# Optimization experiments

Hardware: AMD Instinct MI355X
Metric: run time of the kernel (lower is better)

The kernel has to match this reference:

```python
import math
import jax
import jax.numpy as jnp
from jax import lax
import numpy as np

D_MODEL = 1024
BATCH = 4
SEQ = 4096
DEPTH = 2

GRID_W = 64
CTX_LEN = 256
HEAD_DIM = 64
ATT_HEADS = 6
ATT_KV_HEADS = 2
ATT_W = ATT_HEADS * HEAD_DIM
ATT_KV_W = ATT_KV_HEADS * HEAD_DIM
ATT_WINDOW = 128
ATT_BLOCK = 128
ROPE_THETA = 10000.0
ROPE_FREQS = HEAD_DIM // 4
RWKV_HEADS = 4
RWKV_W = RWKV_HEADS * HEAD_DIM
RWKV_LORA = 64
RWKV_SHIFT_W = 3 * RWKV_W + 4 * RWKV_LORA
RWKV_GN_EPS = 64e-5
SSM_HEADS = 6
SSM_W = SSM_HEADS * HEAD_DIM
SSM_STATE = 128
SSM_GROUPS = 2
SSM_CONV = 3
SSM_CHUNK = 128
SSM_CONV_W = SSM_W + 2 * SSM_GROUPS * SSM_STATE
SSM_NORM_EPS = 1e-5
MIX_W = ATT_W + RWKV_W + SSM_W
IN_SIZES = (ATT_W, ATT_KV_W, ATT_KV_W, ATT_W, RWKV_SHIFT_W, RWKV_W, SSM_W, SSM_CONV_W, 2 * SSM_HEADS)
N_IN = sum(IN_SIZES)
NORM_EPS = 1e-6


def split_cols(h, sizes):
    return jnp.split(h, [int(i) for i in np.cumsum(sizes)[:-1]], axis=-1)


def to_heads(t):
    return t.reshape(t.shape[:-1] + (-1, HEAD_DIM))


def flip_time(ts):
    return tuple(jnp.flip(t, axis=1) for t in ts)


def rms_norm(x, w, eps=NORM_EPS):
    xf = x.astype(jnp.float32)
    y = xf * lax.rsqrt(jnp.mean(xf * xf, axis=-1, keepdims=True) + eps)
    return (y * w.astype(jnp.float32)).astype(x.dtype)


def axial_rope_tables(rows, dtype):
    row = jnp.repeat(jnp.arange(rows), GRID_W)
    col = jnp.tile(jnp.arange(GRID_W), rows)
    pos = jnp.stack([row, col], axis=-1).astype(jnp.float32)
    inv = ROPE_THETA ** (-jnp.arange(ROPE_FREQS, dtype=jnp.float32) / ROPE_FREQS)
    ang = pos[:, :, None] * inv
    return jnp.cos(ang).astype(dtype), jnp.sin(ang).astype(dtype)


def apply_axial_rope(u, cos, sin):
    shp = u.shape
    u = u.reshape(shp[:-1] + (2, 2, ROPE_FREQS))
    u0, u1 = u[..., 0, :], u[..., 1, :]
    cs, sn = cos[None, :, None], sin[None, :, None]
    return jnp.stack([u0 * cs - u1 * sn, u0 * sn + u1 * cs], axis=-2).reshape(shp)


def centred_shift(u, mu):
    prev = jnp.pad(u[:, :-1], ((0, 0), (1, 0), (0, 0)))
    nxt = jnp.pad(u[:, 1:], ((0, 0), (0, 1), (0, 0)))
    return u + mu[0] * (prev - u) + mu[1] * (nxt - u)


def centred_dwconv(u, w, b):
    k = w.shape[0]
    y = lax.conv_general_dilated(u, w[:, None, :], window_strides=(1,), padding=[(k // 2, k // 2)],
                                 dimension_numbers=('NWC', 'WIO', 'NWC'), feature_group_count=u.shape[-1])
    return y + b


def sink_softmax(logits, sink):
    sink_col = jnp.broadcast_to(sink.astype(jnp.float32).reshape(ATT_KV_HEADS, -1, 1, 1), logits.shape[:-1] + (1,))
    return jax.nn.softmax(jnp.concatenate([logits, sink_col], axis=-1), axis=-1)[..., :-1]


def windowed_attention(q, k, v, k_c, v_c, sink):
    bsz, t = q.shape[:2]
    nb = t // ATT_BLOCK
    span = 3 * ATT_BLOCK
    qb = q.reshape(bsz, nb, ATT_BLOCK, ATT_KV_HEADS, -1, HEAD_DIM)

    def band(u):
        up = jnp.pad(u, ((0, 0), (ATT_BLOCK, ATT_BLOCK), (0, 0), (0, 0)))
        up = up.reshape(bsz, nb + 2, ATT_BLOCK, ATT_KV_HEADS, HEAD_DIM)
        return jnp.concatenate([up[:, :-2], up[:, 1:-1], up[:, 2:]], axis=2)

    kb, vb = band(k), band(v)
    scale = HEAD_DIM ** -0.5
    s_loc = jnp.einsum('bnqhgd,bnshd->bnhgqs', qb, kb).astype(jnp.float32) * scale
    s_ctx = jnp.einsum('bnqhgd,bchd->bnhgqc', qb, k_c).astype(jnp.float32) * scale
    qi = jnp.arange(ATT_BLOCK)[:, None]
    kj = jnp.arange(span)[None, :]
    key_pos = jnp.arange(nb)[:, None, None] * ATT_BLOCK + kj - ATT_BLOCK
    valid = (jnp.abs(kj - ATT_BLOCK - qi) <= ATT_WINDOW) & (key_pos >= 0) & (key_pos < t)
    s_loc = jnp.where(valid[None, :, None, None], s_loc, -jnp.inf)
    p = sink_softmax(jnp.concatenate([s_loc, s_ctx], axis=-1), sink).astype(v.dtype)
    o = (jnp.einsum('bnhgqs,bnshd->bnqhgd', p[..., :span], vb)
         + jnp.einsum('bnhgqc,bchd->bnqhgd', p[..., span:], v_c))
    return o.reshape(bsz, t, ATT_W)


def context_attention(q_c, k_c, v_c, sink):
    bsz, lc = q_c.shape[:2]
    qg = q_c.reshape(bsz, lc, ATT_KV_HEADS, -1, HEAD_DIM)
    s = jnp.einsum('bqhgd,bshd->bhgqs', qg, k_c).astype(jnp.float32) * HEAD_DIM ** -0.5
    p = sink_softmax(s, sink).astype(v_c.dtype)
    return jnp.einsum('bhgqs,bshd->bqhgd', p, v_c).reshape(bsz, lc, ATT_W)


def attention_mixer(q, k, v, g, q_c, k_c, v_c, g_c, sink, cos, sin, ctx_out):
    bsz, t = q.shape[:2]
    q = apply_axial_rope(q.reshape(bsz, t, ATT_HEADS, HEAD_DIM), cos, sin)
    k = apply_axial_rope(k.reshape(bsz, t, ATT_KV_HEADS, HEAD_DIM), cos, sin)
    v = v.reshape(bsz, t, ATT_KV_HEADS, HEAD_DIM)
    k_c = k_c.reshape(bsz, -1, ATT_KV_HEADS, HEAD_DIM)
    v_c = v_c.reshape(bsz, -1, ATT_KV_HEADS, HEAD_DIM)
    o_lat = windowed_attention(q, k, v, k_c, v_c, sink) * jax.nn.silu(g)
    o_ctx = None
    if ctx_out:
        o_ctx = context_attention(q_c.reshape(bsz, -1, ATT_HEADS, HEAD_DIM), k_c, v_c, sink) * jax.nn.silu(g_c)
    return o_lat, o_ctx


def rwkv_scan_inputs(r, k, v, wd, ad, w0, w_up, a0, a_up, k_k, k_a):
    w_log = -jax.nn.softplus(-(w0 + jnp.tanh(wd) @ w_up)) - 0.5
    decay = jnp.exp(-jnp.exp(w_log))
    a = jax.nn.sigmoid(a0 + ad @ a_up)
    kk = to_heads(k * k_k)
    kk = kk / jnp.maximum(jnp.sqrt(jnp.sum(kk * kk, axis=-1, keepdims=True)), 1e-12)
    kd = k * (1.0 + (a - 1.0) * k_a)
    return to_heads(r), to_heads(decay), to_heads(kd), to_heads(v), kk, to_heads(a)


def rwkv7_scan(r, w, k, v, kk, a, s0):
    def step(s, inp):
        rt, wt, kt, vt, kkt, at = inp
        sa = jnp.einsum('bhvk,bhk->bhv', s, kkt)
        s = s * wt[:, :, None, :] - sa[..., None] * (kkt * at)[:, :, None, :] + vt[..., None] * kt[:, :, None, :]
        return s, jnp.einsum('bhvk,bhk->bhv', s, rt)

    xs = tuple(jnp.moveaxis(t, 1, 0) for t in (r, w, k, v, kk, a))
    s_final, y = lax.scan(step, s0, xs)
    return jnp.moveaxis(y, 0, 1), s_final


def rwkv_mixer(u_lat, g_lat, u_ctx, g_ctx, mu, w0, w_up, a0, a_up, k_k, k_a, r_k, ln_w, ln_b, ctx_out):
    streams = []
    for u in (u_ctx, u_lat):
        u = centred_shift(u, mu).astype(jnp.float32)
        streams.append(split_cols(u, (RWKV_W, RWKV_W, RWKV_W, 2 * RWKV_LORA, 2 * RWKV_LORA)))
    bsz = u_lat.shape[0]
    y_ctx, y_lat = 0.0, 0.0
    for d in range(2):
        lo = slice(d * RWKV_LORA, (d + 1) * RWKV_LORA)
        ins = [rwkv_scan_inputs(r, k, v, wd[..., lo], ad[..., lo], w0[d], w_up[d], a0[d], a_up[d], k_k[d], k_a[d])
               for r, k, v, wd, ad in streams]
        if d == 1:
            ins = [flip_time(s) for s in ins]
        s0 = jnp.zeros((bsz, RWKV_HEADS, HEAD_DIM, HEAD_DIM), jnp.float32)
        yc, s_ctx = rwkv7_scan(*ins[0], s0)
        yl, _ = rwkv7_scan(*ins[1], s_ctx)
        if d == 1:
            yc, yl = flip_time((yc, yl))
        y_ctx, y_lat = y_ctx + yc, y_lat + yl

    def finish(y, stream, g):
        r, k, v = (to_heads(t) for t in stream[:3])
        mean = jnp.mean(y, axis=-1, keepdims=True)
        var = jnp.mean(jnp.square(y - mean), axis=-1, keepdims=True)
        y = (y - mean) * lax.rsqrt(var + RWKV_GN_EPS)
        bonus = jnp.sum(r * k * r_k, axis=-1, keepdims=True) * v
        out = y.reshape(y.shape[:2] + (RWKV_W,)) * ln_w + ln_b + bonus.reshape(y.shape[:2] + (RWKV_W,))
        return out.astype(g.dtype) * jax.nn.silu(g)

    o_lat = finish(y_lat, streams[1], g_lat)
    o_ctx = finish(y_ctx, streams[0], g_ctx) if ctx_out else None
    return o_lat, o_ctx


def ssd_scan(x, dt, a_neg, b_mat, c_mat, s0):
    bsz, t, h, p = x.shape
    n = b_mat.shape[-1]
    nc, cl = t // SSM_CHUNK, SSM_CHUNK
    rep = h // b_mat.shape[2]
    bh = jnp.repeat(b_mat, rep, axis=2).reshape(bsz, nc, cl, h, n)
    ch = jnp.repeat(c_mat, rep, axis=2).reshape(bsz, nc, cl, h, n)
    xdt = (x * dt[..., None]).reshape(bsz, nc, cl, h, p)
    cum = jnp.cumsum((dt * a_neg).reshape(bsz, nc, cl, h), axis=2)
    idx = jnp.arange(cl)
    lower = (idx[:, None] >= idx[None, :])[None, None, :, :, None]
    decay = jnp.exp(jnp.where(lower, cum[:, :, :, None, :] - cum[:, :, None, :, :], -jnp.inf))
    scores = jnp.einsum('bcihn,bcjhn->bcijh', ch, bh) * decay
    y_diag = jnp.einsum('bcijh,bcjhp->bcihp', scores, xdt)
    tail = jnp.exp(cum[:, :, -1:, :] - cum)
    chunk_states = jnp.einsum('bcjhn,bcjh,bcjhp->bchpn', bh, tail, xdt)
    chunk_decay = jnp.exp(cum[:, :, -1, :])

    def step(s, inp):
        st, dec = inp
        return s * dec[:, :, None, None] + st, s

    s_final, prev = lax.scan(step, s0, (jnp.moveaxis(chunk_states, 1, 0), jnp.moveaxis(chunk_decay, 1, 0)))
    prev = jnp.moveaxis(prev, 0, 1)
    y_off = jnp.einsum('bcihn,bchpn->bcihp', ch, prev) * jnp.exp(cum)[..., None]
    return (y_diag + y_off).reshape(bsz, t, h, p), s_final


def ssd_mixer(z_lat, xbc_lat, dt_lat, z_ctx, xbc_ctx, dt_ctx, conv_w, conv_b, a_log, dt_bias, d_skip, norm_w,
              ctx_out):
    streams = []
    for xbc, dt in ((xbc_ctx, dt_ctx), (xbc_lat, dt_lat)):
        xbc = jax.nn.silu(centred_dwconv(xbc, conv_w, conv_b)).astype(jnp.float32)
        xs, bm, cm = split_cols(xbc, (SSM_W, SSM_GROUPS * SSM_STATE, SSM_GROUPS * SSM_STATE))
# ... rest of the reference not shown
```

## Files before the change

### kernel.hip

```cpp
#include <hip/hip_runtime.h>
#include <hip/hip_bf16.h>
#include <hip/hip_cooperative_groups.h>
#include <cstdio>
namespace cg = cooperative_groups;

#ifndef TEST_PH
#define TEST_PH -1
#endif
#ifndef ONE_LAUNCH
#define ONE_LAUNCH 1
#endif

typedef unsigned short bf16_t;
#define GLAS __attribute__((address_space(3)))
using bf16x8 = __attribute__((ext_vector_type(8))) short;
using f32x4 = __attribute__((ext_vector_type(4))) float;

#define TOK 17408
#define TPB 4352
#define NTHREADS 256
#define LDS_BYTES 76800
#define NPHASES 16
#define CSPLIT 78
#define NSEG1 ((136 - CSPLIT) * 32)
// ... 96 lines not shown
    o.w = pack2(T[(kc * 8 + 6) * 65 + nn], T[(kc * 8 + 7) * 65 + nn]);
    *(uint4*)(Wt + (size_t)(n0 + nn) * Kdim + k0 + kc * 8) = o;
  }
  __syncthreads();
}

__device__ void sincos_d(double x, float& c, float& s) {
  double n = rint(x * 0.63661977236758134308);
  double r = x - n * 1.57079632679489661923;
  double r2 = r * r;
  double sn = r * (1.0 + r2 * (-1.0 / 6 + r2 * (1.0 / 120 + r2 * (-1.0 / 5040 + r2 * (1.0 / 362880 + r2 * (-1.0 / 39916800 + r2 * (1.0 / 6227020800.0)))))));
  double cs = 1.0 + r2 * (-0.5 + r2 * (1.0 / 24 + r2 * (-1.0 / 720 + r2 * (1.0 / 40320 + r2 * (-1.0 / 3628800 + r2 * (1.0 / 479001600.0 + r2 * (-1.0 / 87178291200.0)))))));
  int q = ((int)n) & 3;
  double co, so;
  if (q == 0) { co = cs; so = sn; }
  else if (q == 1) { co = -sn; so = cs; }
  else if (q == 2) { co = -cs; so = -sn; }
  else { co = sn; so = -cs; }
  c = (float)co;
  s = (float)so;
}

__device__ __forceinline__ void deferred_transpose(const Params& p, int t, unsigned char* smem) {
  if (t < 928) {
    const int kt = t / 58, nt = t % 58;
    transpose_tile(p.w_in + (size_t)1024 * 3596, 3596, 1024, p.WtIn + (size_t)3712 * 1024, kt * 64, nt * 64, smem);
  } else {
    const int tt = t - 928, l = tt >> 8, r = tt & 255, kt = r >> 4, nt = r & 15;
    transpose_tile(p.w_out + (size_t)l * 1024 * 1024, 1024, 1024, p.WtOut + (size_t)l * 1024 * 1024, kt * 64, nt * 64, smem);
  }
}
__device__ __forceinline__ void phase_setup(const Params& p, unsigned char* smem) {
  const int T_WIN = 16 * 58, T_WOUT = 0, T_ADA = 2 * 96, T_MISC = 17;
  const int total = T_WIN + T_WOUT + T_ADA + T_MISC;
  const int tid = launder(threadIdx.x);
  if (blockIdx.x == 0 && tid < 8) p.ctrs[tid] = 0u;
  for (int t = blockIdx.x; t < total; t += gridDim.x) {
    if (t < T_WIN) {
      int kt = t / 58, nt = t % 58;
      transpose_tile(p.w_in, 3596, 1024, p.WtIn, kt * 64, nt * 64, smem);
    } else if (t < T_WIN + T_WOUT + T_ADA) {
      int tt = t - T_WIN - T_WOUT, l = tt / 96, n0 = (tt % 96) * 32;
      float* cact = (float*)smem;
      for (int i = tid; i < 5120; i += 256) {
        int j = i >> 10, k = i & 1023;
        float v = (j < 4) ? p.c[j * 1024 + k] : p.c_ctx[k];
        cact[i] = siluf_(v);
      }
      __syncthreads();
      int col = tid & 31, kg = tid >> 5;
      float a0 = 0, a1 = 0, a2 = 0, a3 = 0, a4 = 0;
      const float* wp = p.ada_w + ((size_t)l * 1024 + kg * 128) * 3072 + n0 + col;
#pragma unroll 8
      for (int k = 0; k < 128; ++k) {
        float w = wp[(size_t)k * 3072];
        int kk = kg * 128 + k;
        a0 += cact[kk] * w; a1 += cact[1024 + kk] * w; a2 += cact[2048 + kk] * w; a3 += cact[3072 + kk] * w; a4 += cact[4096 + kk] * w;
      }
      float* red = cact + 5120;
      red[(kg * 5 + 0) * 32 + col] = a0; red[(kg * 5 + 1) * 32 + col] = a1; red[(kg * 5 + 2) * 32 + col] = a2;
      red[(kg * 5 + 3) * 32 + col] = a3; red[(kg * 5 + 4) * 32 + col] = a4;
      __syncthreads();
      if (tid < 160) {
        int j = tid >> 5, cc = tid & 31;
        float s = 0;
#pragma unroll
        for (int g = 0; g < 8; ++g) s += red[(g * 5 + j) * 32 + cc];
        p.mod[(size_t)(l * 5 + j) * 3072 + n0 + cc] = s + p.ada_b[l * 3072 + n0 + cc];
      }
      __syncthreads();
    } else {
      int tt = t - T_WIN - T_WOUT - T_ADA;
      if (tt < 16) {
        for (int i = tid; i < 8192; i += 256) {
          int idx = tt * 8192 + i;
          int arr = idx >> 16, e = idx & 65535;
          int ld = e >> 14, rem = e & 16383, n = rem >> 6, k = rem & 63;
          const float* src = arr ? p.rwkv_a_up : p.rwkv_w_up;
          bf16_t* dst = arr ? p.AupT : p.WupT;
          dst[e] = f2bf(src[((size_t)ld * 64 + k) * 256 + n]);
        }
      } else {
        for (int i = tid; i < 1024; i += 256) {
          int pos = i >> 4, f = i & 15;
          float inv32 = exp2f(-(float)f * 0.83048202372184058f);
          float c, s;
          sincos_d((double)((float)pos * inv32), c, s);
          p.rope[i * 2] = c;
          p.rope[i * 2 + 1] = s;
        }
      }
    }
  }
}

__device__ __forceinline__ void phase_norm(const Params& p, int l) {
  const int tid = launder(threadIdx.x), lane = tid & 63, w = tid >> 6;
  for (int t = blockIdx.x; t < TOK / 4; t += gridDim.x) {
    int r = t * 4 + w, b = r / TPB, pp = r % TPB;
    const float* src;
    if (l == 0) src = (pp < 256) ? p.ctx + ((size_t)b * 256 + pp) * 1024 : p.x + ((size_t)b * 4096 + pp - 256) * 1024;
    else src = (pp < 256) ? p.ctxcur + ((size_t)b * 256 + pp) * 1024 : p.out + ((size_t)b * 4096 + pp - 256) * 1024;
    const float* md = p.mod + (size_t)(l * 5 + ((pp < 256) ? 4 : b)) * 3072;
    const float* nw = p.norm_w + l * 1024;
    float4 v[4];
    float ss = 0;
#pragma unroll
    for (int i = 0; i < 4; ++i) {
      v[i] = *(const float4*)(src + lane * 4 + 256 * i);
      ss += v[i].x * v[i].x + v[i].y * v[i].y + v[i].z * v[i].z + v[i].w * v[i].w;
    }
    ss = sum64(ss);
    float rstd = rsqrtf(ss * (1.f / 1024.f) + 1e-6f);
    if (lane == 0) p.rstd[r] = rstd;
#pragma unroll
    for (int i = 0; i < 4; ++i) {
      int k = lane * 4 + 256 * i;
      float4 n4 = *(const float4*)(nw + k), sc = *(const float4*)(md + 1024 + k), sh = *(const float4*)(md + k);
      float h0 = v[i].x * rstd * n4.x * (1.f + sc.x) + sh.x;
      float h1 = v[i].y * rstd * n4.y * (1.f + sc.y) + sh.y;
      float h2 = v[i].z * rstd * n4.z * (1.f + sc.z) + sh.z;
      float h3 = v[i].w * rstd * n4.w * (1.f + sc.w) + sh.w;
      uint2 o;
      o.x = pack2(h0, h1);
      o.y = pack2(h2, h3);
      *(uint2*)(p.hbuf + (size_t)r * 1024 + k) = o;
    }
  }
}

__device__ __forceinline__ void phase_final(const Params& p) {
  const int tid = launder(threadIdx.x), lane = tid & 63, w = tid >> 6;
  for (int t = blockIdx.x; t < 16384 / 4; t += gridDim.x) {
    int r = t * 4 + w;
    float* src = p.out + (size_t)r * 1024;
    float4 v[4];
    float ss = 0;
#pragma unroll
    for (int i = 0; i < 4; ++i) {
      v[i] = *(const float4*)(src + lane * 4 + 256 * i);
      ss += v[i].x * v[i].x + v[i].y * v[i].y + v[i].z * v[i].z + v[i].w * v[i].w;
    }
    ss = sum64(ss);
    float rstd = rsqrtf(ss * (1.f / 1024.f) + 1e-6f);
#pragma unroll
    for (int i = 0; i < 4; ++i) {
      int k = lane * 4 + 256 * i;
      float4 n4 = *(const float4*)(p.final_norm_w + k);
      float4 o;
      o.x = v[i].x * rstd * n4.x; o.y = v[i].y * rstd * n4.y; o.z = v[i].z * rstd * n4.z; o.w = v[i].w * rstd * n4.w;
      *(float4*)(src + k) = o;
    }
  }
}

template <int MODE>
__device__ __forceinline__ void gemm_tile(const Params& p, int l, int mt_, int nt_, unsigned char* smem) {
  const bf16_t* A = p.hbuf;
  const bf16_t* Bt = (MODE == 0) ? p.WtIn + (size_t)l * 3712 * 1024 : p.WtOut + (size_t)l * 1024 * 1024;
  const int m0 = mt_ * 128, n0 = nt_ * 128;
  bf16_t* As = (bf16_t*)smem;
  bf16_t* Bs = As + 2 * 128 * 72;
  const int tid = launder(threadIdx.x), lane = tid & 63, w = tid >> 6, wr = w >> 1, wc = w & 1, fr = lane & 15, fq = lane >> 4;
  f32x4 acc[4][4];
#pragma unroll
  for (int i = 0; i < 4; ++i)
#pragma unroll
    for (int j = 0; j < 4; ++j) acc[i][j] = (f32x4){0.f, 0.f, 0.f, 0.f};
  unsigned char* lds = smem;
  int sR[4], sC[4];
#pragma unroll
  for (int i = 0; i < 4; ++i) {
    const int bo = tid * 16 + i * 4096;
    const int st = bo >> 10, sb = bo & 1023, swz = sb ^ (((sb >> 9) & 1) << 5);
    sR[i] = (st >> 1) * 16 + (swz >> 6);
    sC[i] = (st & 1) * 32 + ((swz & 63) >> 1);
  }
  const bf16_t* Ag0 = A + (size_t)(m0 + sR[0]) * 1024 + sC[0];
  const bf16_t* Ag1 = A + (size_t)(m0 + sR[1]) * 1024 + sC[1];
  const bf16_t* Ag2 = A + (size_t)(m0 + sR[2]) * 1024 + sC[2];
  const bf16_t* Ag3 = A + (size_t)(m0 + sR[3]) * 1024 + sC[3];
  const bf16_t* Bg0 = Bt + (size_t)(n0 + sR[0]) * 1024 + sC[0];
  const bf16_t* Bg1 = Bt + (size_t)(n0 + sR[1]) * 1024 + sC[1];
  const bf16_t* Bg2 = Bt + (size_t)(n0 + sR[2]) * 1024 + sC[2];
  const bf16_t* Bg3 = Bt + (size_t)(n0 + sR[3]) * 1024 + sC[3];
#define GL_STAGE(q_, kt_)                                                                                                              \
  {                                                                                                                                    \
    unsigned char* base_ = lds + (q_) * 32768 + tid * 16;                                                                              \
    __builtin_amdgcn_global_load_lds((const unsigned*)(Ag0 + (kt_) * 64), (GLAS unsigned*)(base_), 16, 0, 0);                          \
    __builtin_amdgcn_global_load_lds((const unsigned*)(Ag1 + (kt_) * 64), (GLAS unsigned*)(base_ + 4096), 16, 0, 0);                   \
    __builtin_amdgcn_global_load_lds((const unsigned*)(Ag2 + (kt_) * 64), (GLAS unsigned*)(base_ + 8192), 16, 0, 0);                   \
    __builtin_amdgcn_global_load_lds((const unsigned*)(Ag3 + (kt_) * 64), (GLAS unsigned*)(base_ + 12288), 16, 0, 0);                  \
    __builtin_amdgcn_global_load_lds((const unsigned*)(Bg0 + (kt_) * 64), (GLAS unsigned*)(base_ + 16384), 16, 0, 0);                  \
    __builtin_amdgcn_global_load_lds((const unsigned*)(Bg1 + (kt_) * 64), (GLAS unsigned*)(base_ + 16384 + 4096), 16, 0, 0);           \
    __builtin_amdgcn_global_load_lds((const unsigned*)(Bg2 + (kt_) * 64), (GLAS unsigned*)(base_ + 16384 + 8192), 16, 0, 0);           \
    __builtin_amdgcn_global_load_lds((const unsigned*)(Bg3 + (kt_) * 64), (GLAS unsigned*)(base_ + 16384 + 12288), 16, 0, 0);          \
  }
  const int lo = (fr * 64 + fq * 16) ^ ((fr >> 3) << 5);
#define GL_COMPUTE(q_)                                                                                 \
  {                                                                                                    \
    const unsigned char* Ab = lds + (q_) * 32768 + (wr * 4) * 2048 + lo;                               \
    const unsigned char* Bb = lds + (q_) * 32768 + 16384 + (wc * 4) * 2048 + lo;                       \
    _Pragma("unroll") for (int ks = 0; ks < 2; ++ks) {                                                 \
      bf16x8 a[4], b[4];                                                                               \
      _Pragma("unroll") for (int i = 0; i < 4; ++i) {                                                  \
        a[i] = *(const bf16x8*)(Ab + i * 2048 + ks * 1024);                                            \
        b[i] = *(const bf16x8*)(Bb + i * 2048 + ks * 1024);                                            \
      }                                                                                                \
      _Pragma("unroll") for (int i = 0; i < 4; ++i)                                                    \
        _Pragma("unroll") for (int j = 0; j < 4; ++j) acc[i][j] = MFMA(a[i], b[j], acc[i][j]);         \
    }                                                                                                  \
  }
  GL_STAGE(0, 0);
  asm volatile("s_waitcnt vmcnt(0)" ::: "memory");
  __builtin_amdgcn_s_barrier();
  for (int kt = 0; kt < 16; ++kt) {
    const int q = kt & 1;
    if (kt + 1 < 16) GL_STAGE(q ^ 1, kt + 1);
    GL_COMPUTE(q);
    asm volatile("s_waitcnt vmcnt(0) lgkmcnt(0)" ::: "memory");
    __builtin_amdgcn_s_barrier();
  }
  const int cbase = n0 + wc * 64;
  if (MODE == 0) {
    bf16_t* dst;
    int ld, coff;
    if (cbase < 1024) { dst = p.PA; ld = 1024; coff = cbase; }
    else if (cbase < 2048) { dst = p.PR; ld = 1024; coff = cbase - 1024; }
    else if (cbase < 2688) { dst = p.PG; ld = 640; coff = cbase - 2048; }
    else { dst = p.PS; ld = 912; coff = cbase - 2688; }
    bf16_t* wbuf = (bf16_t*)smem + w * (64 * 72);
#pragma unroll
    for (int i = 0; i < 4; ++i) {
#pragma unroll
      for (int j = 0; j < 4; ++j) {
        const int r = m0 + wr * 64 + i * 16 + fq * 4 + j;
        const int pp = r % TPB;
        float v0 = acc[i][0][j], v1 = acc[i][1][j], v2 = acc[i][2][j], v3 = acc[i][3][j];
        if (cbase < 512 && pp >= 256) {
          const int tt = pp - 256, rp = tt >> 6, cp = tt & 63;
          const float2 cs0 = *(const float2*)(p.rope + (rp * 16 + fr) * 2);
          const float2 cs1 = *(const float2*)(p.rope + (cp * 16 + fr) * 2);
          float n0_ = v0 * cs0.x - v1 * cs0.y, n1_ = v0 * cs0.y + v1 * cs0.x;
          float n2_ = v2 * cs1.x - v3 * cs1.y, n3_ = v2 * cs1.y + v3 * cs1.x;
          v0 = n0_; v1 = n1_; v2 = n2_; v3 = n3_;
        }
        if (cbase < 384) { v0 *= 0.125f; v1 *= 0.125f; v2 *= 0.125f; v3 *= 0.125f; }
        bf16_t* o = wbuf + (i * 16 + fq * 4 + j) * 72 + fr;
        o[0] = f2bf(v0); o[16] = f2bf(v1); o[32] = f2bf(v2); o[48] = f2bf(v3);
      }
    }
    __builtin_amdgcn_wave_barrier();
    {
      const int ch = lane & 7;
      const bool chv = (cbase + ch * 8) < 3600;
      const bool halo = (cbase >= 2688) && (cbase + 64 <= 3584);
#pragma unroll
      for (int t = 0; t < 8; ++t) {
        const int rl = (lane >> 3) + 8 * t;
        const uint4 v = *(const uint4*)(wbuf + rl * 72 + ch * 8);
        const int r = m0 + wr * 64 + rl;
        if (chv) *(uint4*)(dst + (size_t)r * ld + coff + ch * 8) = v;
        if (halo) {
          const int pp = r % TPB, q34 = pp % 34, t34 = pp / 34, bb = r / TPB;
          if (q34 == 33 && t34 + 1 < 128) *(uint4*)(p.HALO + ((size_t)(bb * 128 + t34 + 1) * 2 + 0) * 896 + coff + ch * 8) = v;
          if (q34 == 0 && t34 >= 1) *(uint4*)(p.HALO + ((size_t)(bb * 128 + t34 - 1) * 2 + 1) * 896 + coff + ch * 8) = v;
        }
      }
    }
  } else {
    float* wbuf = (float*)smem + w * (64 * 68);
#pragma unroll
    for (int i = 0; i < 4; ++i)
#pragma unroll
      for (int j = 0; j < 4; ++j) {
        float* o = wbuf + (i * 16 + fq * 4 + j) * 68 + fr;
        o[0] = acc[i][0][j]; o[16] = acc[i][1][j]; o[32] = acc[i][2][j]; o[48] = acc[i][3][j];
      }
    __builtin_amdgcn_wave_barrier();
    {
      const int ch = lane & 15;
      const int b = m0 / TPB, pp0 = (m0 % TPB) + wr * 64;
      const bool isc = pp0 < 256;
      const float4 g4 = *(const float4*)(p.mod + (size_t)(l * 5 + (isc ? 4 : b)) * 3072 + 2048 + cbase + ch * 4);
      const float* resb;
      float* dstb;
      if (l == 0) {
        resb = isc ? p.ctx + ((size_t)b * 256 + pp0) * 1024 : p.x + ((size_t)b * 4096 + pp0 - 256) * 1024;
        dstb = isc ? p.ctxcur + ((size_t)b * 256 + pp0) * 1024 : p.out + ((size_t)b * 4096 + pp0 - 256) * 1024;
      } else {
        resb = p.out + ((size_t)b * 4096 + pp0 - 256) * 1024;
        dstb = p.out + ((size_t)b * 4096 + pp0 - 256) * 1024;
      }
#pragma unroll
      for (int t = 0; t < 16; ++t) {
        const int rl = (lane >> 4) + 4 * t;
        const float4 a4 = *(const float4*)(wbuf + rl * 68 + ch * 4);
        const float4 r4 = *(const float4*)(resb + (size_t)rl * 1024 + cbase + ch * 4);
        float4 o4;
        o4.x = r4.x + g4.x * a4.x; o4.y = r4.y + g4.y * a4.y; o4.z = r4.z + g4.z * a4.z; o4.w = r4.w + g4.w * a4.w;
        *(float4*)(dstb + (size_t)rl * 1024 + cbase + ch * 4) = o4;
      }
    }
  }
  __syncthreads();
}

#define G_COMPUTE(buf_)                                                                 \
  {                                                                                     \
    const bf16_t* Ac = As + (buf_) * 128 * 72 + (wr * 64 + fr) * 72 + fq * 8;           \
    const bf16_t* Bc = Bs + (buf_) * 128 * 72 + (wc * 64 + fr) * 72 + fq * 8;           \
    _Pragma("unroll") for (int ks = 0; ks < 2; ++ks) {                                  \
      bf16x8 a[4], b[4];                                                                \
      _Pragma("unroll") for (int i = 0; i < 4; ++i) {                                   \
        a[i] = *(const bf16x8*)(Ac + i * 16 * 72 + ks * 32);                            \
        b[i] = *(const bf16x8*)(Bc + i * 16 * 72 + ks * 32);                            \
      }                                                                                 \
      _Pragma("unroll") for (int i = 0; i < 4; ++i)                                     \
        _Pragma("unroll") for (int j = 0; j < 4; ++j) acc[i][j] = MFMA(a[i], b[j], acc[i][j]); \
    }                                                                                   \
  }
__device__ __forceinline__ void gemm_late_tile(const Params& p, int l, int mt_, int nt_, unsigned char* smem) {
  const bf16_t* Bt = p.WtIn + (size_t)l * 3712 * 1024;
  const int m0 = mt_ * 128, n0 = nt_ * 128;
  bf16_t* As = (bf16_t*)smem;
  bf16_t* Bs = As + 2 * 128 * 72;
  const int tid = launder(threadIdx.x), lane = tid & 63, w = tid >> 6, wr = w >> 1, wc = w & 1, fr = lane & 15, fq = lane >> 4;
  f32x4 acc[4][4];
#pragma unroll
  for (int i = 0; i < 4; ++i)
#pragma unroll
    for (int j = 0; j < 4; ++j) acc[i][j] = (f32x4){0.f, 0.f, 0.f, 0.f};
  const int lrow = tid >> 3, lkc = tid & 7;
  const int bb = m0 / TPB, pp0 = m0 % TPB;
  const bool isc0 = pp0 < 256;
  const float* xbase;
  if (l == 0) xbase = isc0 ? p.ctx + ((size_t)bb * 256 + pp0) * 1024 : p.x + ((size_t)bb * 4096 + pp0 - 256) * 1024;
  else xbase = isc0 ? p.ctxcur + ((size_t)bb * 256 + pp0) * 1024 : p.out + ((size_t)bb * 4096 + pp0 - 256) * 1024;
  const float* xr = xbase + (size_t)lrow * 1024 + lkc * 8;
  const float* md = p.mod + (size_t)(l * 5 + (isc0 ? 4 : bb)) * 3072 + lkc * 8;
  const float* nwp = p.norm_w + l * 1024 + lkc * 8;
  const float rs0 = p.rstd[m0 + lrow], rs1 = p.rstd[m0 + lrow + 32], rs2 = p.rstd[m0 + lrow + 64], rs3 = p.rstd[m0 + lrow + 96];
  const bf16_t* Bg = Bt + (size_t)(n0 + lrow) * 1024 + lkc * 8;
  float4 xa0, xb0, xa1, xb1, xa2, xb2, xa3, xb3, nwa, nwb, sca, scb, sha, shb;
  uint4 lb0, lb1, lb2, lb3;
#define L_LOAD(kt_)                                                                                   \
  {                                                                                                   \
    const int ko_ = (kt_) * 64;                                                                       \
    xa0 = *(const float4*)(xr + ko_); xb0 = *(const float4*)(xr + ko_ + 4);                            \
    xa1 = *(const float4*)(xr + 32 * 1024 + ko_); xb1 = *(const float4*)(xr + 32 * 1024 + ko_ + 4);    \
    xa2 = *(const float4*)(xr + 64 * 1024 + ko_); xb2 = *(const float4*)(xr + 64 * 1024 + ko_ + 4);    \
    xa3 = *(const float4*)(xr + 96 * 1024 + ko_); xb3 = *(const float4*)(xr + 96 * 1024 + ko_ + 4);    \
    lb0 = *(const uint4*)(Bg + ko_); lb1 = *(const uint4*)(Bg + (size_t)32 * 1024 + ko_);              \
    lb2 = *(const uint4*)(Bg + (size_t)64 * 1024 + ko_); lb3 = *(const uint4*)(Bg + (size_t)96 * 1024 + ko_); \
    nwa = *(const float4*)(nwp + ko_); nwb = *(const float4*)(nwp + ko_ + 4);                          \
    sca = *(const float4*)(md + 1024 + ko_); scb = *(const float4*)(md + 1024 + ko_ + 4);              \
    sha = *(const float4*)(md + ko_); shb = *(const float4*)(md + ko_ + 4);                            \
  }
#define L_ROW(xa_, xb_, rs_, i_, buf_)                                                                \
  {                                                                                                   \
    uint4 o_;                                                                                         \
    o_.x = pack2(xa_.x * rs_ * nwa.x * (1.f + sca.x) + sha.x, xa_.y * rs_ * nwa.y * (1.f + sca.y) + sha.y); \
    o_.y = pack2(xa_.z * rs_ * nwa.z * (1.f + sca.z) + sha.z, xa_.w * rs_ * nwa.w * (1.f + sca.w) + sha.w); \
    o_.z = pack2(xb_.x * rs_ * nwb.x * (1.f + scb.x) + shb.x, xb_.y * rs_ * nwb.y * (1.f + scb.y) + shb.y); \
    o_.w = pack2(xb_.z * rs_ * nwb.z * (1.f + scb.z) + shb.z, xb_.w * rs_ * nwb.w * (1.f + scb.w) + shb.w); \
    *(uint4*)(As + (buf_) * 128 * 72 + (lrow + 32 * (i_)) * 72 + lkc * 8) = o_;                       \
  }
#define L_STORE(buf_)                                                                                 \
  {                                                                                                   \
    L_ROW(xa0, xb0, rs0, 0, buf_) L_ROW(xa1, xb1, rs1, 1, buf_) L_ROW(xa2, xb2, rs2, 2, buf_) L_ROW(xa3, xb3, rs3, 3, buf_) \
    *(uint4*)(Bs + (buf_) * 128 * 72 + lrow * 72 + lkc * 8) = lb0;                                    \
    *(uint4*)(Bs + (buf_) * 128 * 72 + (lrow + 32) * 72 + lkc * 8) = lb1;                             \
    *(uint4*)(Bs + (buf_) * 128 * 72 + (lrow + 64) * 72 + lkc * 8) = lb2;                             \
    *(uint4*)(Bs + (buf_) * 128 * 72 + (lrow + 96) * 72 + lkc * 8) = lb3;                             \
  }
  L_LOAD(0);
  L_STORE(0);
  __syncthreads();
  for (int kt = 0; kt < 16; ++kt) {
    L_LOAD((kt + 1 < 16) ? kt + 1 : 15);
    G_COMPUTE(kt & 1);
    L_STORE((kt + 1) & 1);
    __syncthreads();
  }
  const int cbase = n0 + wc * 64;
    bf16_t* dst;
    int ld, coff;
    if (cbase < 1024) { dst = p.PA; ld = 1024; coff = cbase; }
    else if (cbase < 2048) { dst = p.PR; ld = 1024; coff = cbase - 1024; }
    else if (cbase < 2688) { dst = p.PG; ld = 640; coff = cbase - 2048; }
    else { dst = p.PS; ld = 912; coff = cbase - 2688; }
    bf16_t* wbuf = (bf16_t*)smem + w * (64 * 72);
#pragma unroll
    for (int i = 0; i < 4; ++i) {
#pragma unroll
      for (int j = 0; j < 4; ++j) {
        const int r = m0 + wr * 64 + i * 16 + fq * 4 + j;
        const int pp = r % TPB;
        float v0 = acc[i][0][j], v1 = acc[i][1][j], v2 = acc[i][2][j], v3 = acc[i][3][j];
        if (cbase < 512 && pp >= 256) {
          const int tt = pp - 256, rp = tt >> 6, cp = tt & 63;
          const float2 cs0 = *(const float2*)(p.rope + (rp * 16 + fr) * 2);
          const float2 cs1 = *(const float2*)(p.rope + (cp * 16 + fr) * 2);
          float n0_ = v0 * cs0.x - v1 * cs0.y, n1_ = v0 * cs0.y + v1 * cs0.x;
          float n2_ = v2 * cs1.x - v3 * cs1.y, n3_ = v2 * cs1.y + v3 * cs1.x;
          v0 = n0_; v1 = n1_; v2 = n2_; v3 = n3_;
        }
        if (cbase < 384) { v0 *= 0.125f; v1 *= 0.125f; v2 *= 0.125f; v3 *= 0.125f; }
        bf16_t* o = wbuf + (i * 16 + fq * 4 + j) * 72 + fr;
        o[0] = f2bf(v0); o[16] = f2bf(v1); o[32] = f2bf(v2); o[48] = f2bf(v3);
      }
    }
    __builtin_amdgcn_wave_barrier();
    {
      const int ch = lane & 7;
      const bool chv = (cbase + ch * 8) < 3600;
      const bool halo = (cbase >= 2688) && (cbase + 64 <= 3584);
#pragma unroll
      for (int t = 0; t < 8; ++t) {
        const int rl = (lane >> 3) + 8 * t;
        const uint4 v = *(const uint4*)(wbuf + rl * 72 + ch * 8);
        const int r = m0 + wr * 64 + rl;
        if (chv) *(uint4*)(dst + (size_t)r * ld + coff + ch * 8) = v;
        if (halo) {
          const int pp = r % TPB, q34 = pp % 34, t34 = pp / 34, bb = r / TPB;
          if (q34 == 33 && t34 + 1 < 128) *(uint4*)(p.HALO + ((size_t)(bb * 128 + t34 + 1) * 2 + 0) * 896 + coff + ch * 8) = v;
          if (q34 == 0 && t34 >= 1) *(uint4*)(p.HALO + ((size_t)(bb * 128 + t34 - 1) * 2 + 1) * 896 + coff + ch * 8) = v;
        }
      }
    }
  __syncthreads();
}

__device__ __forceinline__ void phase_inproj(const Params& p, int l, unsigned char* smem) {
  if ((gridDim.x & 7) == 0) {
    const int x = blockIdx.x & 7, slot = blockIdx.x >> 3, nslot = gridDim.x >> 3;
    for (int j = slot; j < 17 * 24; j += nslot) { const int ne = j % 24; gemm_tile<0>(p, l, (j / 24) * 8 + x, (ne < 16) ? ne : ne + 5, smem); }
  } else {
    for (int t = blockIdx.x; t < 136 * 24; t += gridDim.x) { const int ne = t % 24; gemm_tile<0>(p, l, t / 24, (ne < 16) ? ne : ne + 5, smem); }
  }
}
__device__ __forceinline__ void phase_outproj(const Params& p, int l, unsigned char* smem) {
  if ((gridDim.x & 7) == 0) {
    const int x = blockIdx.x & 7, slot = blockIdx.x >> 3, nslot = gridDim.x >> 3;
    for (int j = slot; j < 17 * 8; j += nslot) {
      const int mt = (j >> 3) * 8 + x, nt = j & 7;
      if (l == 1 && (mt % 34) < 2) continue;
      gemm_tile<1>(p, l, mt, nt, smem);
    }
  } else {
    for (int t = blockIdx.x; t < 136 * 8; t += gridDim.x) {
      int mt = t >> 3, nt = t & 7;
      if (l == 1 && (mt % 34) < 2) continue;
      gemm_tile<1>(p, l, mt, nt, smem);
    }
  }
}

#define PRE_ARR ((size_t)TOK * 512)
__device__ __forceinline__ void rwkv_prep_tile(const Params& p, int l, int tile, unsigned char* smem) {
  const int d = tile & 1, tb = (tile >> 1) % 136, b = tile / 272;
  bf16_t* raw = (bf16_t*)smem;
  bf16_t* Aw = raw + 34 * 384;
  bf16_t* Aa = Aw + 32 * 72;
  const int tid = launder(threadIdx.x), lane = tid & 63, w = tid >> 6, fr = lane & 15, fq = lane >> 4;
  const int p0 = tb * 32;
  const int slo = (p0 < 256) ? 0 : 256, shi = (p0 < 256) ? 255 : 4351;
  const size_t rowbase = (size_t)b * TPB;
  const int ld2 = l * 2 + d;
  for (int q = tid; q < 34 * 48; q += 256) {
    const int rr = q / 48, cc = q % 48;
    const int tr = p0 - 1 + rr;
    const int col = (cc < 32) ? (256 + cc * 8) : ((cc < 40) ? (768 + d * 64 + (cc - 32) * 8) : (896 + d * 64 + (cc - 40) * 8));
    uint4 v = make_uint4(0, 0, 0, 0);
    if (tr >= slo && tr <= shi) v = *(const uint4*)(p.PR + (rowbase + tr) * 1024 + col);
    *(uint4*)(raw + rr * 384 + cc * 8) = v;
  }
  __syncthreads();
  const float* mu0 = p.rwkv_mu + (size_t)(l * 2 + 0) * 1024;
  const float* mu1 = p.rwkv_mu + (size_t)(l * 2 + 1) * 1024;
  {
    const int ca = tid & 63;
    const float m0wd = mu0[768 + d * 64 + ca], m1wd = mu1[768 + d * 64 + ca];
    const float m0ad = mu0[896 + d * 64 + ca], m1ad = mu1[896 + d * 64 + ca];
#pragma unroll 2
    for (int it = 0; it < 8; ++it) {
      const int i = w + 4 * it;
      const bf16_t* r0 = raw + (i + 1) * 384 + ca;
      float u = bf2f(r0[256]), up = bf2f(r0[256 - 384]), un = bf2f(r0[256 + 384]);
      Aw[i * 72 + ca] = f2bf(tanhf_(u + m0wd * (up - u) + m1wd * (un - u)));
      u = bf2f(r0[320]); up = bf2f(r0[320 - 384]); un = bf2f(r0[320 + 384]);
      Aa[i * 72 + ca] = f2bf(u + m0ad * (up - u) + m1ad * (un - u));
    }
  }
  __syncthreads();
  bf16x8 aw[2][2], aa[2][2];
#pragma unroll
  for (int mt = 0; mt < 2; ++mt)
#pragma unroll
    for (int ks = 0; ks < 2; ++ks) {
      aw[mt][ks] = *(const bf16x8*)(Aw + (mt * 16 + fr) * 72 + ks * 32 + fq * 8);
      aa[mt][ks] = *(const bf16x8*)(Aa + (mt * 16 + fr) * 72 + ks * 32 + fq * 8);
    }
  float kkr[2][4][4];
  float ssq[2][4];
#pragma unroll
  for (int mt = 0; mt < 2; ++mt)
#pragma unroll
    for (int j = 0; j < 4; ++j) ssq[mt][j] = 0.f;
#pragma unroll
  for (int nt = 0; nt < 4; ++nt) {
    const int c = w * 64 + nt * 16 + fr;
    const float m0k = mu0[256 + c], m1k = mu1[256 + c], kkc = p.rwkv_k_k[ld2 * 256 + c];
#pragma unroll
    for (int mt = 0; mt < 2; ++mt)
#pragma unroll
      for (int j = 0; j < 4; ++j) {
        const int i = mt * 16 + fq * 4 + j;
        const bf16_t* r0 = raw + (i + 1) * 384 + c;
        const float u = bf2f(r0[0]), up = bf2f(r0[-384]), un = bf2f(r0[384]);
        const float kq = (u + m0k * (up - u) + m1k * (un - u)) * kkc;
        kkr[mt][nt][j] = kq;
        ssq[mt][j] += kq * kq;
      }
  }
  float inv[2][4];
#pragma unroll
  for (int mt = 0; mt < 2; ++mt)
#pragma unroll
    for (int j = 0; j < 4; ++j) {
      const float tot = sum16(ssq[mt][j]);
      inv[mt][j] = frcp(fmaxf(__builtin_amdgcn_sqrtf(tot), 1e-12f));
    }
  __syncthreads();
  bf16_t* stg = (bf16_t*)smem;
#pragma unroll
  for (int nt = 0; nt < 4; ++nt) {
    const int c = w * 64 + nt * 16 + fr;
    const bf16_t* wup = p.WupT + ((size_t)(ld2 * 256 + c)) * 64 + fq * 8;
    const bf16_t* aup = p.AupT + ((size_t)(ld2 * 256 + c)) * 64 + fq * 8;
    const bf16x8 bw0 = *(const bf16x8*)wup, bw1 = *(const bf16x8*)(wup + 32);
    const bf16x8 ba0 = *(const bf16x8*)aup, ba1 = *(const bf16x8*)(aup + 32);
    const float w0c = p.rwkv_w0[ld2 * 256 + c], a0c = p.rwkv_a0[ld2 * 256 + c];
#pragma unroll
    for (int mt = 0; mt < 2; ++mt) {
      f32x4 accw = (f32x4){0.f, 0.f, 0.f, 0.f}, acca = (f32x4){0.f, 0.f, 0.f, 0.f};
      accw = MFMA(aw[mt][0], bw0, accw);
      accw = MFMA(aw[mt][1], bw1, accw);
      acca = MFMA(aa[mt][0], ba0, acca);
      acca = MFMA(aa[mt][1], ba1, acca);
#pragma unroll
      for (int j = 0; j < 4; ++j) {
        const int i = mt * 16 + fq * 4 + j;
        const float ew = 0.6065306597f * sigmoidf_(w0c + accw[j]);
        const float a = sigmoidf_(a0c + acca[j]);
        const float kk = kkr[mt][nt][j] * inv[mt][j];
        bf16_t* o = stg + i * 264 + c;
        o[0] = f2bf(ew);
        o[32 * 264] = f2bf(a);
        o[2 * 32 * 264] = f2bf(kk);
      }
    }
  }
  __syncthreads();
#pragma unroll
  for (int t = 0; t < 12; ++t) {
    const int q = tid + 256 * t;
    const int arr = q >> 10, i = (q >> 5) & 31, ch = q & 31;
    const uint4 v = *(const uint4*)(stg + (arr * 32 + i) * 264 + ch * 8);
    *(uint4*)(p.PRE + (size_t)arr * PRE_ARR + ((rowbase + p0 + i) * 2 + d) * 256 + ch * 8) = v;
  }
  __syncthreads();
}
__device__ __forceinline__ void ssd_conv_tile(const Params& p, int l, int tile, unsigned char* smem);
__device__ __forceinline__ void ssd_dtcum_tile(const Params& p, int l, int tile, unsigned char* smem);
__device__ __forceinline__ void phase_rwkvprep(const Params& p, int l, unsigned char* smem) {
  for (int t = blockIdx.x; t < 1088 + 512 + 544; t += gridDim.x) {
    if (t < 1088) rwkv_prep_tile(p, l, t, smem);
    else if (t < 1600) ssd_conv_tile(p, l, t - 1088, smem);
    else ssd_dtcum_tile(p, l, t - 1600, smem);
  }
}

typedef float v2f __attribute__((ext_vector_type(2)));
template <bool DUAL>
__device__ __forceinline__ void rwkv_tile(const Params& p, int l, int tile, unsigned char* smem) {
  const int part = tile >> 7;
  const int rg = tile & 3, h = (tile >> 2) & 3, b = (tile >> 4) & 3, d = (tile >> 6) & 1;
  const int cbeg = (part == 0) ? 0 : CSPLIT, cend = (part == 0) ? CSPLIT : 136;
  bf16_t* raw = (bf16_t*)smem;
  bf16_t* pre = raw + 34 * 192;
  float* rec = (float*)(smem + 13056 + 12288);
  const int tid = launder(threadIdx.x), lane = tid & 63, w = tid >> 6, fr = lane & 15, fq = lane >> 4;
  const int row = rg * 16 + w * 4 + fq;
  const int c0 = fr * 4;
  const int ld2 = l * 2 + d;
  const size_t rowbase = (size_t)b * TPB;
  const int lc = (tid & 15) * 4;
  const float* mu0 = p.rwkv_mu + (size_t)(l * 2 + 0) * 1024 + h * 64 + lc;
  const float* mu1 = p.rwkv_mu + (size_t)(l * 2 + 1) * 1024 + h * 64 + lc;
  const float4 m0r = *(const float4*)mu0, m1r = *(const float4*)mu1;
  const float4 m0k = *(const float4*)(mu0 + 256), m1k = *(const float4*)(mu1 + 256);
  const float4 m0v = *(const float4*)(mu0 + 512), m1v = *(const float4*)(mu1 + 512);
  const float4 ka4 = *(const float4*)(p.rwkv_k_a + ld2 * 256 + h * 64 + lc);
  v2f sA = {0.f, 0.f}, sB = {0.f, 0.f};
  v2f iA = {(row == c0) ? 1.f : 0.f, (row == c0 + 1) ? 1.f : 0.f}, iB = {(row == c0 + 2) ? 1.f : 0.f, (row == c0 + 3) ? 1.f : 0.f};
  const int pcc = tid % 24, prow = tid / 24;
  const bool pact = tid < 240;
  const bf16_t* rbase_g = p.PR + rowbase * 1024 + (pcc >> 3) * 256 + h * 64 + (pcc & 7) * 8;
  const bf16_t* pbase_g = p.PRE + (size_t)(pcc >> 3) * PRE_ARR + (rowbase * 2 + d) * 256 + h * 64 + (pcc & 7) * 8;
  uint4 pf0, pf1, pf2, pf3, pg0, pg1, pg2, pg3;
#define RW_GEOM(cix_, plo_, slo_, shi_)                                                   \
  {                                                                                       \
    const int st0_ = (cix_) * 32;                                                         \
    if (st0_ < 256) { slo_ = 0; shi_ = 255; plo_ = (d == 0) ? st0_ : 224 - st0_; }         \
    else { slo_ = 256; shi_ = 4351; plo_ = (d == 0) ? st0_ : 4576 - st0_; }                \
  }
#define RW_PF1(dst_, rr_, plo_, slo_, shi_)                                                         \
  {                                                                                                 \
    const int tr_ = (plo_) - 1 + (rr_);                                                             \
    dst_ = make_uint4(0, 0, 0, 0);                                                                  \
    if (pact && (rr_) < 34 && tr_ >= (slo_) && tr_ <= (shi_)) dst_ = *(const uint4*)(rbase_g + (size_t)tr_ * 1024); \
  }
#define RW_PG1(dst_, rr_, plo_)                                                                     \
  {                                                                                                 \
    dst_ = make_uint4(0, 0, 0, 0);                                                                  \
    if (pact && (rr_) < 32) dst_ = *(const uint4*)(pbase_g + (size_t)((plo_) + (rr_)) * 512);       \
  }
#define RW_PREFETCH(cix_)                                                                 \
  {                                                                                       \
    int plo_, slo_, shi_;                                                                 \
    RW_GEOM(cix_, plo_, slo_, shi_);                                                      \
    RW_PF1(pf0, prow, plo_, slo_, shi_); RW_PF1(pf1, prow + 10, plo_, slo_, shi_);        \
    RW_PF1(pf2, prow + 20, plo_, slo_, shi_); RW_PF1(pf3, prow + 30, plo_, slo_, shi_);   \
    RW_PG1(pg0, prow, plo_); RW_PG1(pg1, prow + 10, plo_);                                \
    RW_PG1(pg2, prow + 20, plo_); RW_PG1(pg3, prow + 30, plo_);                           \
  }
#define RW_STASH()                                                                        \
  {                                                                                       \
    if (pact) {                                                                           \
      *(uint4*)(raw + prow * 192 + pcc * 8) = pf0;                                        \
      *(uint4*)(raw + (prow + 10) * 192 + pcc * 8) = pf1;                                 \
      *(uint4*)(raw + (prow + 20) * 192 + pcc * 8) = pf2;                                 \
      if (prow + 30 < 34) *(uint4*)(raw + (prow + 30) * 192 + pcc * 8) = pf3;             \
      *(uint4*)(pre + prow * 192 + pcc * 8) = pg0;                                        \
      *(uint4*)(pre + (prow + 10) * 192 + pcc * 8) = pg1;                                 \
      *(uint4*)(pre + (prow + 20) * 192 + pcc * 8) = pg2;                                 \
      if (prow + 30 < 32) *(uint4*)(pre + (prow + 30) * 192 + pcc * 8) = pg3;             \
    }                                                                                     \
  }
  RW_PREFETCH(cbeg);
  RW_STASH();
  __syncthreads();
  for (int cix = cbeg; cix < cend; ++cix) {
    int plo, slo, shi;
    RW_GEOM(cix, plo, slo, shi);
#pragma unroll
    for (int k = 0; k < 2; ++k) {
      const int i = (tid >> 4) + 16 * k;
      const int ri = (d == 0) ? i + 1 : 32 - i;
      const bf16_t* r0 = raw + ri * 192 + lc;
      const bf16_t* q0 = pre + (ri - 1) * 192 + lc;
      float rs[4], ksv[4], vs[4];
#pragma unroll
      for (int sl = 0; sl < 3; ++sl) {
        const uint2 uc = *(const uint2*)(r0 + sl * 64), up = *(const uint2*)(r0 + sl * 64 - 192), un = *(const uint2*)(r0 + sl * 64 + 192);
        const float4 m0 = (sl == 0) ? m0r : ((sl == 1) ? m0k : m0v);
        const float4 m1 = (sl == 0) ? m1r : ((sl == 1) ? m1k : m1v);
        float* dst = (sl == 0) ? rs : ((sl == 1) ? ksv : vs);
        float u, a, n;
        u = __uint_as_float(uc.x << 16); a = __uint_as_float(up.x << 16); n = __uint_as_float(un.x << 16);
        dst[0] = u + m0.x * (a - u) + m1.x * (n - u);
        u = __uint_as_float(uc.x & 0xffff0000u); a = __uint_as_float(up.x & 0xffff0000u); n = __uint_as_float(un.x & 0xffff0000u);
        dst[1] = u + m0.y * (a - u) + m1.y * (n - u);
        u = __uint_as_float(uc.y << 16); a = __uint_as_float(up.y << 16); n = __uint_as_float(un.y << 16);
        dst[2] = u + m0.z * (a - u) + m1.z * (n - u);
        u = __uint_as_float(uc.y & 0xffff0000u); a = __uint_as_float(up.y & 0xffff0000u); n = __uint_as_float(un.y & 0xffff0000u);
        dst[3] = u + m0.w * (a - u) + m1.w * (n - u);
      }
      const uint2 ue = *(const uint2*)(q0), ua = *(const uint2*)(q0 + 64), uk = *(const uint2*)(q0 + 128);
      const float ew[4] = {__uint_as_float(ue.x << 16), __uint_as_float(ue.x & 0xffff0000u), __uint_as_float(ue.y << 16), __uint_as_float(ue.y & 0xffff0000u)};
      const float av[4] = {__uint_as_float(ua.x << 16), __uint_as_float(ua.x & 0xffff0000u), __uint_as_float(ua.y << 16), __uint_as_float(ua.y & 0xffff0000u)};
      const float kk[4] = {__uint_as_float(uk.x << 16), __uint_as_float(uk.x & 0xffff0000u), __uint_as_float(uk.y << 16), __uint_as_float(uk.y & 0xffff0000u)};
      const float kav[4] = {ka4.x, ka4.y, ka4.z, ka4.w};
      float4 o0, o1, o2, o3, o4, o5;
      float* f0 = (float*)&o0; float* f1 = (float*)&o1; float* f2 = (float*)&o2; float* f3 = (float*)&o3; float* f4 = (float*)&o4; float* f5 = (float*)&o5;
#pragma unroll
      for (int e = 0; e < 4; ++e) {
        f0[e] = __expf(-ew[e]);
        f1[e] = kk[e];
        f2[e] = kk[e] * av[e];
        f3[e] = ksv[e] * (1.f + (av[e] - 1.f) * kav[e]);
        f4[e] = rs[e];
        f5[e] = vs[e];
      }
      float* rp = rec + i * 384 + lc;
      *(float4*)(rp) = o0; *(float4*)(rp + 64) = o1; *(float4*)(rp + 128) = o2;
      *(float4*)(rp + 192) = o3; *(float4*)(rp + 256) = o4; *(float4*)(rp + 320) = o5;
    }
    __syncthreads();
    if (cix + 1 < cend) RW_PREFETCH(cix + 1);
    {
      const float* rp = rec + c0;
      const float* vp = rec + 320 + row;
      float4 w4 = *(const float4*)(rp), kk4 = *(const float4*)(rp + 64), kb4 = *(const float4*)(rp + 128);
      float4 kd4 = *(const float4*)(rp + 192), r4 = *(const float4*)(rp + 256);
      float v = vp[0];
      float ykeep = 0.f, gkeep = 0.f;
#pragma unroll 2
      for (int i = 0; i < 32; ++i) {
        const int inx = (i + 1) & 31;
        const float4 nw4 = *(const float4*)(rp + inx * 384), nkk4 = *(const float4*)(rp + inx * 384 + 64), nkb4 = *(const float4*)(rp + inx * 384 + 128);
        const float4 nkd4 = *(const float4*)(rp + inx * 384 + 192), nr4 = *(const float4*)(rp + inx * 384 + 256);
        const float nv = vp[inx * 384];
        v2f t = sA * (v2f){kk4.x, kk4.y};
        t = sB * (v2f){kk4.z, kk4.w} + t;
        float sa = t.x + t.y, ia = 0.f;
        if (DUAL) {
          v2f ti = iA * (v2f){kk4.x, kk4.y};
          ti = iB * (v2f){kk4.z, kk4.w} + ti;
          ia = ti.x + ti.y;
          sa += dppf<0xB1>(sa); ia += dppf<0xB1>(ia);
          sa += dppf<0x4E>(sa); ia += dppf<0x4E>(ia);
          sa += dppf<0x141>(sa); ia += dppf<0x141>(ia);
          sa += dppf<0x140>(sa); ia += dppf<0x140>(ia);
        } else {
          sa = sum16(sa);
        }
        v2f cA = sA * (v2f){w4.x, w4.y} + (v2f){kd4.x, kd4.y} * v;
        v2f cB = sB * (v2f){w4.z, w4.w} + (v2f){kd4.z, kd4.w} * v;
        sA = cA - (v2f){kb4.x, kb4.y} * sa;
        sB = cB - (v2f){kb4.z, kb4.w} * sa;
        v2f u = sA * (v2f){r4.x, r4.y};
        u = sB * (v2f){r4.z, r4.w} + u;
        float y = u.x + u.y, g = 0.f;
        if (DUAL) {
          iA = iA * (v2f){w4.x, w4.y} - (v2f){kb4.x, kb4.y} * ia;
          iB = iB * (v2f){w4.z, w4.w} - (v2f){kb4.z, kb4.w} * ia;
          v2f ui = iA * (v2f){r4.x, r4.y};
          ui = iB * (v2f){r4.z, r4.w} + ui;
// ... 752 lines not shown
```

Measured before the change: 1.788 ms.

## Use 256x128 tiles with direct global-to-LDS loads for input projection GEMM

Adds a 256-row by 128-column GEMM tile for the input projection. It stages A and B with global_load_lds into swizzled, double-buffered LDS and gives each wave 4x8 MFMA accumulators. The first 64 row-tiles use the big tile, and the remaining 8 row-tiles fall back to the old 128x128 path. The aim is more operand reuse per load and fewer LDS round trips. The costs are more registers, which can lower occupancy, and dropping the old XCD-aware tile distribution.

After: 1.763 ms. About the same (-1.4%).

```diff
diff --git a/kernel.hip b/kernel.hip
--- a/kernel.hip
+++ b/kernel.hip
@@ -422,6 +422,121 @@
         *(float4*)(dstb + (size_t)rl * 1024 + cbase + ch * 4) = o4;
       }
     }
+  }
+  __syncthreads();
+}
+
+__device__ __forceinline__ void gemm_tile256(const Params& p, int l, int mt_, int nt_, unsigned char* smem) {
+  const bf16_t* A = p.hbuf;
+  const bf16_t* Bt = p.WtIn + (size_t)l * 3712 * 1024;
+  const int m0 = mt_ * 256, n0 = nt_ * 128;
+  const int tid = launder(threadIdx.x), lane = tid & 63, w = tid >> 6, fr = lane & 15, fq = lane >> 4;
+  f32x4 acc[4][8];
+#pragma unroll
+  for (int i = 0; i < 4; ++i)
+#pragma unroll
+    for (int j = 0; j < 8; ++j) acc[i][j] = (f32x4){0.f, 0.f, 0.f, 0.f};
+  unsigned char* lds = smem;
+  int sR[4], sC[4];
+#pragma unroll
+  for (int i = 0; i < 4; ++i) {
+    const int bo = tid * 16 + i * 4096;
+    const int st = bo >> 10, sb = bo & 1023, swz = sb ^ (((sb >> 9) & 1) << 5);
+    sR[i] = st * 16 + (swz >> 6);
+    sC[i] = (swz & 63) >> 1;
+  }
+  const bf16_t* Ag0 = A + (size_t)(m0 + sR[0]) * 1024 + sC[0];
+  const bf16_t* Ag1 = A + (size_t)(m0 + sR[1]) * 1024 + sC[1];
+  const bf16_t* Ag2 = A + (size_t)(m0 + sR[2]) * 1024 + sC[2];
+  const bf16_t* Ag3 = A + (size_t)(m0 + sR[3]) * 1024 + sC[3];
+  const bf16_t* Bg0 = Bt + (size_t)(n0 + sR[0]) * 1024 + sC[0];
+  const bf16_t* Bg1 = Bt + (size_t)(n0 + sR[1]) * 1024 + sC[1];
+#define GQ_STAGE(q_, kt_)                                                                                                              \
+  {                                                                                                                                    \
+    unsigned char* base_ = lds + (q_) * 24576 + tid * 16;                                                                              \
+    __builtin_amdgcn_global_load_lds((const unsigned*)(Ag0 + (kt_) * 32), (GLAS unsigned*)(base_), 16, 0, 0);                          \
+    __builtin_amdgcn_global_load_lds((const unsigned*)(Ag1 + (kt_) * 32), (GLAS unsigned*)(base_ + 4096), 16, 0, 0);                   \
+    __builtin_amdgcn_global_load_lds((const unsigned*)(Ag2 + (kt_) * 32), (GLAS unsigned*)(base_ + 8192), 16, 0, 0);                   \
+    __builtin_amdgcn_global_load_lds((const unsigned*)(Ag3 + (kt_) * 32), (GLAS unsigned*)(base_ + 12288), 16, 0, 0);                  \
+    __builtin_amdgcn_global_load_lds((const unsigned*)(Bg0 + (kt_) * 32), (GLAS unsigned*)(base_ + 16384), 16, 0, 0);                  \
+    __builtin_amdgcn_global_load_lds((const unsigned*)(Bg1 + (kt_) * 32), (GLAS unsigned*)(base_ + 16384 + 4096), 16, 0, 0);           \
+  }
+  const int lo = (fr * 64 + fq * 16) ^ ((fr >> 3) << 5);
+  GQ_STAGE(0, 0);
+  asm volatile("s_waitcnt vmcnt(0)" ::: "memory");
+  __builtin_amdgcn_s_barrier();
+  for (int kt = 0; kt < 32; ++kt) {
+    const int q = kt & 1;
+    if (kt + 1 < 32) GQ_STAGE(q ^ 1, kt + 1);
+    {
+      const unsigned char* Ab = lds + q * 24576 + (w * 4) * 1024 + lo;
+      const unsigned char* Bb = lds + q * 24576 + 16384 + lo;
+      bf16x8 a[4];
+#pragma unroll
+      for (int i = 0; i < 4; ++i) a[i] = *(const bf16x8*)(Ab + i * 1024);
+#pragma unroll
+      for (int jh = 0; jh < 2; ++jh) {
+        bf16x8 b[4];
+#pragma unroll
+        for (int j = 0; j < 4; ++j) b[j] = *(const bf16x8*)(Bb + (jh * 4 + j) * 1024);
+#pragma unroll
+        for (int i = 0; i < 4; ++i)
+#pragma unroll
+          for (int j = 0; j < 4; ++j) acc[i][jh * 4 + j] = MFMA(a[i], b[j], acc[i][jh * 4 + j]);
+      }
+    }
+    asm volatile("s_waitcnt vmcnt(0) lgkmcnt(0)" ::: "memory");
+    __builtin_amdgcn_s_barrier();
+  }
+#pragma unroll
+  for (int hc = 0; hc < 2; ++hc) {
+    const int cbase = n0 + hc * 64;
+    bf16_t* dst;
+    int ld, coff;
+    if (cbase < 1024) { dst = p.PA; ld = 1024; coff = cbase; }
+    else if (cbase < 2048) { dst = p.PR; ld = 1024; coff = cbase - 1024; }
+    else if (cbase < 2688) { dst = p.PG; ld = 640; coff = cbase - 2048; }
+    else { dst = p.PS; ld = 912; coff = cbase - 2688; }
+    bf16_t* wbuf = (bf16_t*)smem + w * (64 * 72);
+#pragma unroll
+    for (int i = 0; i < 4; ++i) {
+#pragma unroll
+      for (int j = 0; j < 4; ++j) {
+        const int r = m0 + w * 64 + i * 16 + fq * 4 + j;
+        const int pp = r % TPB;
+        float v0 = acc[i][hc * 4 + 0][j], v1 = acc[i][hc * 4 + 1][j], v2 = acc[i][hc * 4 + 2][j], v3 = acc[i][hc * 4 + 3][j];
+        if (cbase < 512 && pp >= 256) {
+          const int tt = pp - 256, rp = tt >> 6, cp = tt & 63;
+          const float2 cs0 = *(const float2*)(p.rope + (rp * 16 + fr) * 2);
+          const float2 cs1 = *(const float2*)(p.rope + (cp * 16 + fr) * 2);
+          float n0_ = v0 * cs0.x - v1 * cs0.y, n1_ = v0 * cs0.y + v1 * cs0.x;
+          float n2_ = v2 * cs1.x - v3 * cs1.y, n3_ = v2 * cs1.y + v3 * cs1.x;
+          v0 = n0_; v1 = n1_; v2 = n2_; v3 = n3_;
+        }
+        if (cbase < 384) { v0 *= 0.125f; v1 *= 0.125f; v2 *= 0.125f; v3 *= 0.125f; }
+        bf16_t* o = wbuf + (i * 16 + fq * 4 + j) * 72 + fr;
+        o[0] = f2bf(v0); o[16] = f2bf(v1); o[32] = f2bf(v2); o[48] = f2bf(v3);
+      }
+    }
+    __builtin_amdgcn_wave_barrier();
+    {
+      const int ch = lane & 7;
+      const bool chv = (cbase + ch * 8) < 3600;
+      const bool halo = (cbase >= 2688) && (cbase + 64 <= 3584);
+#pragma unroll
+      for (int t = 0; t < 8; ++t) {
+        const int rl = (lane >> 3) + 8 * t;
+        const uint4 v = *(const uint4*)(wbuf + rl * 72 + ch * 8);
+        const int r = m0 + w * 64 + rl;
+        if (chv) *(uint4*)(dst + (size_t)r * ld + coff + ch * 8) = v;
+        if (halo) {
+          const int pp = r % TPB, q34 = pp % 34, t34 = pp / 34, bb = r / TPB;
+          if (q34 == 33 && t34 + 1 < 128) *(uint4*)(p.HALO + ((size_t)(bb * 128 + t34 + 1) * 2 + 0) * 896 + coff + ch * 8) = v;
+          if (q34 == 0 && t34 >= 1) *(uint4*)(p.HALO + ((size_t)(bb * 128 + t34 - 1) * 2 + 1) * 896 + coff + ch * 8) = v;
+        }
+      }
+    }
+    __builtin_amdgcn_wave_barrier();
   }
   __syncthreads();
 }
@@ -555,7 +670,9 @@
 __device__ __forceinline__ void phase_inproj(const Params& p, int l, unsigned char* smem) {
   if ((gridDim.x & 7) == 0) {
     const int x = blockIdx.x & 7, slot = blockIdx.x >> 3, nslot = gridDim.x >> 3;
-    for (int j = slot; j < 17 * 24; j += nslot) { const int ne = j % 24; gemm_tile<0>(p, l, (j / 24) * 8 + x, (ne < 16) ? ne : ne + 5, smem); }
+    (void)x; (void)slot; (void)nslot;
+    for (int t = blockIdx.x; t < 64 * 24; t += gridDim.x) { const int ne = t % 24; gemm_tile256(p, l, t / 24, (ne < 16) ? ne : ne + 5, smem); }
+    for (int t = blockIdx.x; t < 8 * 24; t += gridDim.x) { const int ne = t % 24; gemm_tile<0>(p, l, 128 + t / 24, (ne < 16) ? ne : ne + 5, smem); }
   } else {
     for (int t = blockIdx.x; t < 136 * 24; t += gridDim.x) { const int ne = t % 24; gemm_tile<0>(p, l, t / 24, (ne < 16) ? ne : ne + 5, smem); }
   }
```
